# Kernel tuning notes

Measured on AMD Instinct MI355X. Metric: run time of the kernel, lower is better.

The kernel has to match this reference:

```python
import math
import jax, jax.numpy as jnp
from jax import lax
import numpy as np

D_MODEL = 1024
BATCH = 8
SEQ = 2048
DEPTH = 1
DEC_BATCH = 128
DEC_SEQ = 8

M_HEADS = 4
M_V = (2 * D_MODEL) // M_HEADS
M_QK = M_V // 2
M_QK_W = M_HEADS * M_QK
M_V_W = M_HEADS * M_V
S_INNER = 2 * D_MODEL
S_HEADDIM = 64
S_HEADS = S_INNER // S_HEADDIM
S_GROUPS = 4
S_HPG = S_HEADS // S_GROUPS
S_STATE = 128
S_CONV_CH = S_INNER + 2 * S_GROUPS * S_STATE
CONV_W = 4
D_FF = 2816
CHUNK = 128
EPS = 1e-6
N_MOD = 9
SPLITS = (M_QK_W, M_QK_W, M_V_W, M_V_W, M_HEADS, M_HEADS, S_INNER, S_CONV_CH, S_HEADS, D_MODEL, D_MODEL)
IN_W = 2 * M_QK_W + 2 * M_V_W + 2 * M_HEADS + S_INNER + S_CONV_CH + S_HEADS + 2 * D_MODEL


def _rmsnorm(x, g):
    x32 = x.astype(jnp.float32)
    y = x32 * lax.rsqrt(jnp.mean(x32 * x32, axis=-1, keepdims=True) + EPS)
    return (y * g.astype(jnp.float32)).astype(x.dtype)


def _modulate(xn, shift, scale):
    return xn * (1.0 + scale[:, None, :]) + shift[:, None, :]


def _swiglu(u, w1, w3, w2):
    return (jax.nn.silu(u @ w1) * (u @ w3)) @ w2


def _split_cols(a):
    idx = np.cumsum(np.array(SPLITS))[:-1].tolist()
    return jnp.split(a, idx, axis=-1)


def _causal_conv(x, buf, w, b):
    T = x.shape[1]
    xp = jnp.concatenate([buf, x], axis=1)
    out = xp[:, 0:T] * w[0]
    for j in range(1, CONV_W):
        out = out + xp[:, j:j + T] * w[j]
    return out + b, xp[:, -(CONV_W - 1):]


def _to_chunks(a, L):
    B, T = a.shape[0], a.shape[1]
    return jnp.moveaxis(a.reshape((B, T // L, L) + a.shape[2:]), 1, 0)


def _from_chunks(a):
    a = jnp.moveaxis(a, 0, 1)
    return a.reshape((a.shape[0], a.shape[1] * a.shape[2]) + a.shape[3:])


def _mlstm(q, k, v, i_pre, f_pre, C0, n0, m0):
    T = q.shape[1]
    L = math.gcd(T, CHUNK)
    f32 = jnp.float32
    q = q.astype(f32)
    k = k.astype(f32) * (M_QK ** -0.5)
    v = v.astype(f32)
    ig = i_pre.astype(f32)
    lf = jax.nn.log_sigmoid(f_pre.astype(f32))
    mask = jnp.tril(jnp.ones((L, L), dtype=bool))[None, :, :, None]

    def step(carry, inp):
        C, n, m = carry
        qc, kc, vc, ic, lfc = inp
        b = jnp.cumsum(lfc, axis=1)
        dmat = jnp.where(mask, b[:, :, None, :] - b[:, None, :, :] + ic[:, None, :, :], -jnp.inf)
        inter = b + m[:, None, :]
        mt = jnp.maximum(inter, jnp.max(dmat, axis=2))
        w_tok = jnp.exp(dmat - mt[:, :, None, :])
        w_st = jnp.exp(inter - mt)
        s = jnp.einsum('bthd,bshd->btsh', qc, kc) * w_tok
        num = jnp.einsum('btsh,bshv->bthv', s, vc) + w_st[..., None] * jnp.einsum('bthd,bhdv->bthv', qc, C)
        den = jnp.sum(s, axis=2) + w_st * jnp.einsum('bthd,bhd->bth', qc, n)
        h = num / jnp.maximum(jnp.abs(den), jnp.exp(-mt))[..., None]
        m_new = mt[:, -1]
        b_last = b[:, -1]
        ws = jnp.exp(b_last[:, None, :] - b + ic - m_new[:, None, :])
        decay = jnp.exp(b_last + m - m_new)
        C_new = decay[..., None, None] * C + jnp.einsum('bsh,bshd,bshv->bhdv', ws, kc, vc)
        n_new = decay[..., None] * n + jnp.einsum('bsh,bshd->bhd', ws, kc)
        return (C_new, n_new, m_new), h

    xs = (_to_chunks(q, L), _to_chunks(k, L), _to_chunks(v, L), _to_chunks(ig, L), _to_chunks(lf, L))
    (C1, n1, m1), h = lax.scan(step, (C0.astype(f32), n0.astype(f32), m0.astype(f32)), xs)
    return _from_chunks(h), C1, n1, m1


def _ssd(x, dt, A, Bm, Cm, h0):
    T = x.shape[1]
    L = math.gcd(T, CHUNK)
    mask = jnp.tril(jnp.ones((L, L), dtype=bool))[None, :, :, None, None]

    def step(h, inp):
        xc, dtc, bc, cc = inp
        cum = jnp.cumsum(dtc * A, axis=1)
        lmat = jnp.exp(jnp.where(mask, cum[:, :, None] - cum[:, None, :], -jnp.inf))
        xdt = xc * dtc[..., None]
        cb = jnp.einsum('btgn,bsgn->btsg', cc, bc)
        y = (jnp.einsum('btsg,btsge,bsgep->btgep', cb, lmat, xdt)
             + jnp.exp(cum)[..., None] * jnp.einsum('btgn,bgepn->btgep', cc, h))
        decay = jnp.exp(cum[:, -1:] - cum)
        h_new = (jnp.exp(cum[:, -1])[..., None, None] * h
                 + jnp.einsum('bsgn,bsge,bsgep->bgepn', bc, decay, xdt))
        return h_new, y

    xs = (_to_chunks(x, L), _to_chunks(dt, L), _to_chunks(Bm, L), _to_chunks(Cm, L))
    h1, y = lax.scan(step, h0, xs)
    return _from_chunks(y), h1


def _layer(x, c, st, p):
    C0, n0, m0, mconv0, ssm0, sconv0 = st
    Bsz, T, _ = x.shape
    f32 = jnp.float32
    mod = jax.nn.silu(c) @ p['ada_w'] + p['ada_b']
    sh1, sc1, g1, sh2, sc2, g2, sh3, sc3, g3 = jnp.split(mod, N_MOD, axis=-1)
    u = _modulate(_rmsnorm(x, p['norm_ff1']), sh1, sc1)
    x = x + 0.5 * g1[:, None, :] * _swiglu(u, p['ff1_w1'], p['ff1_w3'], p['ff1_w2'])
    u = _modulate(_rmsnorm(x, p['norm_mix']), sh2, sc2)
    mq, mk, mv, mo, mi, mf, z, xbc, dtp, ga, gb = _split_cols(u @ p['w_in'])
    qk, mconv1 = _causal_conv(jnp.concatenate([mq, mk], axis=-1), mconv0, p['m_conv_w'], p['m_conv_b'])
    qk = jax.nn.silu(qk)
    q = qk[..., :M_QK_W].reshape(Bsz, T, M_HEADS, M_QK)
    k = qk[..., M_QK_W:].reshape(Bsz, T, M_HEADS, M_QK)
    v = mv.reshape(Bsz, T, M_HEADS, M_V)
    i_pre = mi + p['m_if_b'][:M_HEADS]
    f_pre = mf + p['m_if_b'][M_HEADS:]
    hm, C1, n1, m1 = _mlstm(q, k, v, i_pre, f_pre, C0, n0, m0)
    mu = jnp.mean(hm, axis=-1, keepdims=True)
    var = jnp.mean(jnp.square(hm - mu), axis=-1, keepdims=True)
    hm = (hm - mu) * lax.rsqrt(var + EPS) * p['m_head_g'].astype(f32).reshape(M_HEADS, M_V)
    hm = hm * jax.nn.sigmoid(mo.astype(f32)).reshape(Bsz, T, M_HEADS, M_V)
    ya = hm.reshape(Bsz, T, M_V_W).astype(x.dtype) @ p['w_pa']
    xbc, sconv1 = _causal_conv(xbc, sconv0, p['s_conv_w'], p['s_conv_b'])
    xbc = jax.nn.silu(xbc).astype(f32)
    xs = xbc[..., :S_INNER].reshape(Bsz, T, S_GROUPS, S_HPG, S_HEADDIM)
    Bm = xbc[..., S_INNER:S_INNER + S_GROUPS * S_STATE].reshape(Bsz, T, S_GROUPS, S_STATE)
    Cm = xbc[..., S_INNER + S_GROUPS * S_STATE:].reshape(Bsz, T, S_GROUPS, S_STATE)
    dt = jax.nn.softplus((dtp + p['s_dt_bias']).astype(f32)).reshape(Bsz, T, S_GROUPS, S_HPG)
    A = -jnp.exp(p['s_A_log'].astype(f32)).reshape(S_GROUPS, S_HPG)
    h0 = ssm0.astype(f32).reshape(Bsz, S_GROUPS, S_HPG, S_HEADDIM, S_STATE)
    ys, h1 = _ssd(xs, dt, A, Bm, Cm, h0)
    ys = ys + p['s_D'].astype(f32).reshape(S_GROUPS, S_HPG)[..., None] * xs
    gated = ys.reshape(Bsz, T, S_INNER) * jax.nn.silu(z.astype(f32))
    gg = gated.reshape(Bsz, T, S_GROUPS, S_INNER // S_GROUPS)
    gg = gg * lax.rsqrt(jnp.mean(gg * gg, axis=-1, keepdims=True) + EPS)
    gated = gg.reshape(Bsz, T, S_INNER) * p['s_norm_g'].astype(f32)
    yb = gated.astype(x.dtype) @ p['w_pb']
    ssm1 = h1.reshape(Bsz, S_HEADS, S_HEADDIM, S_STATE)
    merged = jax.nn.sigmoid(ga) * ya + jax.nn.sigmoid(gb) * yb
    x = x + g2[:, None, :] * (merged @ p['w_out'])
    u = _modulate(_rmsnorm(x, p['norm_ff2']), sh3, sc3)
    x = x + 0.5 * g3[:, None, :] * _swiglu(u, p['ff2_w1'], p['ff2_w3'], p['ff2_w2'])
    return x, (C1, n1, m1, mconv1, ssm1, sconv1)


def setup_inputs(seed: int = 0) -> dict:
    key = jax.random.key(seed)
    ks = iter(jax.random.split(key, 48))
    f32 = jnp.float32

    def nrm(shape, scale):
        return jax.random.normal(next(ks), shape, f32) * scale

    def gain(shape):
        return 1.0 + nrm(shape, 0.05)

    D = D_MODEL
    dt0 = jnp.exp(jax.random.uniform(next(ks), (DEPTH, S_HEADS), f32, math.log(1e-3), math.log(1e-1)))
    f_bias = jnp.linspace(3.0, 6.0, M_HEADS, dtype=f32)[None, :] + nrm((DEPTH, M_HEADS), 0.1)
    return {
        'x_prompt': nrm((BATCH, SEQ, D), 1.0),
        'x_sample': nrm((DEC_BATCH, DEC_SEQ, D), 1.0),
        'c_prompt': nrm((BATCH, D), 1.0),
        'c_sample': nrm((DEC_BATCH, D), 1.0),
        'state_mlstm_C': nrm((DEPTH, DEC_BATCH, M_HEADS, M_QK, M_V), M_QK ** -0.5),
        'state_mlstm_n': nrm((DEPTH, DEC_BATCH, M_HEADS, M_QK), M_QK ** -0.5),
        'state_mlstm_m': nrm((DEPTH, DEC_BATCH, M_HEADS), 0.5),
        'state_mlstm_conv': nrm((DEPTH, DEC_BATCH, CONV_W - 1, 2 * M_QK_W), 1.0),
        'state_ssm': nrm((DEPTH, DEC_BATCH, S_HEADS, S_HEADDIM, S_STATE), 0.1),
        'state_ssm_conv': nrm((DEPTH, DEC_BATCH, CONV_W - 1, S_CONV_CH), 1.0),
        'ada_w': nrm((DEPTH, D, N_MOD * D), 0.5 * D ** -0.5),
        'ada_b': nrm((DEPTH, N_MOD * D), 0.02),
        'norm_ff1': gain((DEPTH, D)),
        'ff1_w1': nrm((DEPTH, D, D_FF), D ** -0.5),
        'ff1_w3': nrm((DEPTH, D, D_FF), D ** -0.5),
        'ff1_w2': nrm((DEPTH, D_FF, D), D_FF ** -0.5),
        'norm_mix': gain((DEPTH, D)),
        'w_in': nrm((DEPTH, D, IN_W), D ** -0.5),
        'm_conv_w': nrm((DEPTH, CONV_W, 2 * M_QK_W), CONV_W ** -0.5),
        'm_conv_b': nrm((DEPTH, 2 * M_QK_W), 0.02),
        'm_if_b': jnp.concatenate([nrm((DEPTH, M_HEADS), 0.1), f_bias], axis=-1),
        'm_head_g': gain((DEPTH, M_V_W)),
        'w_pa': nrm((DEPTH, M_V_W, D), M_V_W ** -0.5),
        's_conv_w': nrm((DEPTH, CONV_W, S_CONV_CH), CONV_W ** -0.5),
        's_conv_b': nrm((DEPTH, S_CONV_CH), 0.02),
        's_dt_bias': dt0 + jnp.log(-jnp.expm1(-dt0)),
        's_A_log': jnp.log(jax.random.uniform(next(ks), (DEPTH, S_HEADS), f32, 1.0, 16.0)),
        's_D': 1.0 + nrm((DEPTH, S_HEADS), 0.1),
        's_norm_g': gain((DEPTH, S_INNER)),
        'w_pb': nrm((DEPTH, S_INNER, D), S_INNER ** -0.5),
        'w_out': nrm((DEPTH, D, D), D ** -0.5),
        'norm_ff2': gain((DEPTH, D)),
        'ff2_w1': nrm((DEPTH, D, D_FF), D ** -0.5),
        'ff2_w3': nrm((DEPTH, D, D_FF), D ** -0.5),
        'ff2_w2': nrm((DEPTH, D_FF, D), D_FF ** -0.5),
        'final_norm': gain((D,)),
    }


def reference(x_prompt, x_sample, c_prompt, c_sample, state_mlstm_C, state_mlstm_n, state_mlstm_m,
              state_mlstm_conv, state_ssm, state_ssm_conv, ada_w, ada_b, norm_ff1, ff1_w1, ff1_w3,
              ff1_w2, norm_mix, w_in, m_conv_w, m_conv_b, m_if_b, m_head_g, w_pa, s_conv_w, s_conv_b,
              s_dt_bias, s_A_log, s_D, s_norm_g, w_pb, w_out, norm_ff2, ff2_w1, ff2_w3, ff2_w2,
# ... rest of the reference not shown
```

## Files before the change

kernel.hip:

```cpp
#include <hip/hip_runtime.h>
#include <hip/hip_cooperative_groups.h>
#include <cstdio>
#include <cstdint>
namespace cg = cooperative_groups;

#ifndef MK_LAUNCH_PER_PHASE
#define MK_LAUNCH_PER_PHASE 0
#endif

constexpr int DM = 1024, SEQ = 2048, NBP = 8, NBS = 128, TS = 8;
constexpr int MP = NBP * SEQ, MS = NBS * TS, MT = MP + MS, NBID = NBP + NBS;
constexpr int DFF = 2816, NMOD = 9 * DM;
constexpr int ZP = 13568;
constexpr int ZQ = 0, ZK = 1024, ZV = 2048, ZO = 4096, ZZ = 6144, ZX = 8192, ZGA = 11264, ZGB = 12288, ZG = 13312;
constexpr float EPS = 1e-6f;
constexpr int NTHREADS = 512;

constexpr size_t MiB = 1u << 20;
constexpr size_t WS_CTL = 0;
constexpr size_t WS_WUP1 = 1 * MiB;
constexpr size_t WS_WDN1 = WS_WUP1 + 11 * MiB;
constexpr size_t WS_WUP2 = WS_WDN1 + 6 * MiB;
constexpr size_t WS_WDN2 = WS_WUP2 + 11 * MiB;
constexpr size_t WS_WIN = WS_WDN2 + 6 * MiB;
constexpr size_t WS_WPA = WS_WIN + 27 * MiB;
constexpr size_t WS_WPB = WS_WPA + 4 * MiB;
constexpr size_t WS_WOUT = WS_WPB + 4 * MiB;
constexpr size_t WS_MOD = WS_WOUT + 2 * MiB;
constexpr size_t WS_U = WS_MOD + 5 * MiB;
constexpr size_t WS_H = WS_U + 34 * MiB;
constexpr size_t WS_X1 = WS_H + 94 * MiB;
constexpr size_t WS_ZIN = WS_X1 + 68 * MiB;
constexpr size_t WS_GATES = WS_ZIN + 451 * MiB;
constexpr size_t WS_YS = WS_GATES + 5 * MiB;
constexpr size_t WS_DEN = WS_YS + 68 * MiB;
constexpr size_t WS_HA = WS_DEN + 1 * MiB;
constexpr size_t WS_HB = WS_HA + 68 * MiB;
constexpr size_t WS_CV = WS_HA;
constexpr size_t WS_XS = WS_CV + 170 * MiB;
constexpr size_t WS_U2 = WS_ZIN;
constexpr size_t WS_FDN1 = WS_XS + 4 * MiB;
constexpr size_t WS_FDN2 = WS_FDN1 + 6 * MiB;
constexpr size_t WS_FPA = WS_FDN2 + 6 * MiB;
constexpr size_t WS_FPB = WS_FPA + 4 * MiB;
constexpr size_t WS_FOUT = WS_FPB + 4 * MiB;
constexpr size_t WS_FG = WS_FOUT + 2 * MiB;
constexpr size_t WS_END = WS_FG + 1 * MiB;
constexpr int CW_CNT = 4096, CNT_STRIDE = 5120;
constexpr size_t WS_NUM = WS_H;
constexpr size_t WS_TMP = WS_YS;
static_assert(WS_END <= 1024 * MiB, "workspace map");

#define LAS __attribute__((address_space(3)))
typedef unsigned short bf16_t;
typedef short bf16x8 __attribute__((ext_vector_type(8)));
typedef short s16x4 __attribute__((ext_vector_type(4)));
typedef float f32x4 __attribute__((ext_vector_type(4)));
typedef float f32x2 __attribute__((ext_vector_type(2)));
typedef unsigned u32x4 __attribute__((ext_vector_type(4)));
typedef unsigned u32x2 __attribute__((ext_vector_type(2)));

typedef __bf16 bf16x2_t __attribute__((ext_vector_type(2)));
__device__ __forceinline__ unsigned cvt_pk_bf16(float lo, float hi) { const bf16x2_t v = {(__bf16)lo, (__bf16)hi}; return __builtin_bit_cast(unsigned, v); }
__device__ __forceinline__ float bf2f(unsigned short b) { return __uint_as_float(((unsigned)b) << 16); }
__device__ __forceinline__ float bflo(unsigned w) { return __uint_as_float(w << 16); }
__device__ __forceinline__ float bfhi(unsigned w) { return __uint_as_float(w & 0xffff0000u); }
__device__ __forceinline__ float fast_exp(float x) { return __builtin_amdgcn_exp2f(x * 1.4426950408889634f); }
__device__ __forceinline__ float sigmoidf_(float x) { return __builtin_amdgcn_rcpf(1.0f + fast_exp(-x)); }
__device__ __forceinline__ float siluf_(float x) { return x * sigmoidf_(x); }
__device__ __forceinline__ u32x4 pack8(const float (&v)[8], float s) {
    u32x4 w; w.x = cvt_pk_bf16(v[0] * s, v[1] * s); w.y = cvt_pk_bf16(v[2] * s, v[3] * s); w.z = cvt_pk_bf16(v[4] * s, v[5] * s); w.w = cvt_pk_bf16(v[6] * s, v[7] * s); return w;
}
__device__ __forceinline__ u32x2 pack4(const f32x4 v) { u32x2 w; w.x = cvt_pk_bf16(v[0], v[1]); w.y = cvt_pk_bf16(v[2], v[3]); return w; }
__device__ __forceinline__ void unpack8(const u32x4 v, float (&x)[8]) { x[0] = bflo(v.x); x[1] = bfhi(v.x); x[2] = bflo(v.y); x[3] = bfhi(v.y); x[4] = bflo(v.z); x[5] = bfhi(v.z); x[6] = bflo(v.w); x[7] = bfhi(v.w); }
__device__ __forceinline__ size_t fo_index(int r, int k, int K) { return ((size_t)((r >> 4) * (K >> 5) + (k >> 5))) * 512 + (size_t)((((r & 15) + 16 * ((k >> 3) & 3)) << 3) + (k & 7)); }
__device__ __forceinline__ float wave_scan_add(float v) {
    v += __builtin_bit_cast(float, __builtin_amdgcn_update_dpp(0, __builtin_bit_cast(int, v), 0x111, 0xf, 0xf, true));
    v += __builtin_bit_cast(float, __builtin_amdgcn_update_dpp(0, __builtin_bit_cast(int, v), 0x112, 0xf, 0xf, true));
    v += __builtin_bit_cast(float, __builtin_amdgcn_update_dpp(0, __builtin_bit_cast(int, v), 0x114, 0xf, 0xf, true));
    v += __builtin_bit_cast(float, __builtin_amdgcn_update_dpp(0, __builtin_bit_cast(int, v), 0x118, 0xf, 0xf, true));
    v += __builtin_bit_cast(float, __builtin_amdgcn_update_dpp(0, __builtin_bit_cast(int, v), 0x142, 0xa, 0xf, true));
    v += __builtin_bit_cast(float, __builtin_amdgcn_update_dpp(0, __builtin_bit_cast(int, v), 0x143, 0xc, 0xf, true));
    return v;
}
__device__ __forceinline__ float wave_scan_max(float v) {
    const int ninf = (int)0xff800000u;
    v = fmaxf(v, __builtin_bit_cast(float, __builtin_amdgcn_update_dpp(ninf, __builtin_bit_cast(int, v), 0x111, 0xf, 0xf, false)));
    v = fmaxf(v, __builtin_bit_cast(float, __builtin_amdgcn_update_dpp(ninf, __builtin_bit_cast(int, v), 0x112, 0xf, 0xf, false)));
    v = fmaxf(v, __builtin_bit_cast(float, __builtin_amdgcn_update_dpp(ninf, __builtin_bit_cast(int, v), 0x114, 0xf, 0xf, false)));
    v = fmaxf(v, __builtin_bit_cast(float, __builtin_amdgcn_update_dpp(ninf, __builtin_bit_cast(int, v), 0x118, 0xf, 0xf, false)));
    v = fmaxf(v, __builtin_bit_cast(float, __builtin_amdgcn_update_dpp(ninf, __builtin_bit_cast(int, v), 0x142, 0xa, 0xf, false)));
    v = fmaxf(v, __builtin_bit_cast(float, __builtin_amdgcn_update_dpp(ninf, __builtin_bit_cast(int, v), 0x143, 0xc, 0xf, false)));
    return v;
}
__device__ __forceinline__ float wave_sum(float v) { return __builtin_bit_cast(float, __builtin_amdgcn_readlane(__builtin_bit_cast(int, wave_scan_add(v)), 63)); }

struct Params {
    const float* in[36];
    float* out;
    unsigned char* ws;
    int ph_lo, ph_hi, itm, pad;
};

namespace pg8 {
constexpr int BM = 256, BK = 64, HALF = 128, HTB = HALF * BK * 2, STAGE_BYTES = 8 * HTB, NXCD = 8, WGM = 8;
__host__ __device__ __forceinline__ int lds_byte(int r, int c) { const int st = (r >> 4) * 2 + (c >> 5), rr = r & 15, cc = c & 31, ob = rr * 64 + cc * 2; return st * 1024 + (ob ^ (((ob >> 9) & 1) << 5)); }
__host__ __device__ __forceinline__ void stage_rc(int b, int& R, int& C) { const int st = b / 1024, sb = b % 1024, swz = sb ^ (((sb >> 9) & 1) << 5); R = (st >> 1) * 16 + swz / 64; C = (st & 1) * 32 + (swz % 64) / 2; }
__host__ __device__ __forceinline__ int perm32(int rho) { const int n = rho >> 4, i = rho & 15; return 8 * (i >> 2) + 4 * n + (i & 3); }

struct Unit { int pm, pn, w; };
struct Gemm { const bf16_t* A0; const bf16_t* A1; const bf16_t* B0; const bf16_t* B1; int K; };

struct OrderSample { int c;
    __device__ bool next(int i, Unit& u) const { if (i > 0 || c >= 208) return false; const int x = c & 7, j = c >> 3; u.pm = 64 + (x >> 1); u.pn = (x & 1) * 26 + j; u.w = 0; return true; } };
struct OrderPrompt { int c;
    __device__ bool next(int i, Unit& u) const { const int x = c & 7, j = c >> 3; int q; if (j < 24) { if (i >= 17) return false; q = i * 24 + j; } else { if (i >= 1) return false; q = 408 + (j - 24); }
        u.pm = 8 * x + (q & 7); u.pn = q >> 3; u.w = 0; return true; } };
struct Order {
    int nM, nN, nwg, G, c, dual;
    __device__ void init(int M, int N, int G_, int c_, int dual_) { nM = M / BM; nN = N / BM; nwg = nM * nN; G = G_; c = c_; dual = dual_; }
    __device__ void init_from(int M, int N, int G_, int c_, int first, int lim) { nM = M / BM; nN = N / BM; nwg = lim; G = G_; c = first + c_; dual = 0; }
    __device__ bool next(int i, Unit& u) const {
        const int ti = dual ? (i >> 1) : i;
        const long L = (long)ti * G + c; if (L >= nwg) return false;
        int wgid = (int)L; { const int tot = nM * nN, q = tot / NXCD, r = tot % NXCD, xcd = wgid % NXCD, off = wgid / NXCD; wgid = (xcd < r ? xcd * (q + 1) : r * (q + 1) + (xcd - r) * q) + off; }
        const int nig = WGM * nN, gid = wgid / nig, fm = gid * WGM, gsz = (nM - fm) < WGM ? (nM - fm) : WGM;
        u.pm = fm + ((wgid % nig) % gsz); u.pn = (wgid % nig) / gsz; u.w = dual ? (i & 1) : 0; return true;
    }
};

// ... 381 lines not shown
        for (unsigned j = 0; j < 16; ++j) { const unsigned c = xb_ld(&bar[XB_XCNT(j)]); sum += c; cnt += (c > 0u) ? 1u : 0u; mine = (j == x) ? c : mine; }
        if (sum == G) break;
        __builtin_amdgcn_s_sleep(1);
        if ((++sp & 255u) == 0u) { if (xb_ld(&bar[XB_TMO])) break; if (sp > XB_SPIN_CAP) { atomicAdd(&bar[XB_TMO], 1u); break; } }
    }
    nloc = mine > 0u ? mine : 1u; nx = cnt > 0u ? cnt : 1u;
}
__device__ __forceinline__ void xcd_barrier(const XcdBarrier& b) {
    asm volatile("s_waitcnt vmcnt(0)" ::: "memory");
    __syncthreads();
    if (threadIdx.x == 0) {
        unsigned* bar = b.bar;
        __builtin_amdgcn_s_waitcnt(0);
        unsigned nloc = b.st[0], nx = b.st[1];
        if (nloc == 0u) { xcd_barrier_complete(bar, b.x, nloc, nx); b.st[0] = nloc; b.st[1] = nx; }
        const unsigned old = xb_add(&bar[XB_XSUB(b.x)], 1u);
        const unsigned gen = old / nloc;
        if (old + 1u == (gen + 1u) * nloc) {
            __builtin_amdgcn_fence(__ATOMIC_RELEASE, "agent");
            asm volatile("s_waitcnt vmcnt(0)" ::: "memory");
            const unsigned og = xb_add(&bar[XB_TOP], 1u);
            const unsigned tg = og / nx;
            if (og + 1u == (tg + 1u) * nx) xb_add(&bar[XB_TOPGEN], 1u);
            else XB_SPIN(xb_ld(&bar[XB_TOPGEN]) == tg, bar);
            __builtin_amdgcn_fence(__ATOMIC_ACQUIRE, "agent");
            xb_add(&bar[XB_XGEN(b.x)], 1u);
            asm volatile("s_waitcnt vmcnt(0)" ::: "memory");
        } else {
            XB_SPIN(xb_ld(&bar[XB_XGEN(b.x)]) == gen, bar);
            __builtin_amdgcn_fence(__ATOMIC_ACQUIRE, "agent");
            asm volatile("s_waitcnt vmcnt(0)" ::: "memory");
        }
    }
    __syncthreads();
}


template <class SrcFn>
__device__ __forceinline__ void transpose_item(const SrcFn& src, int K, bf16_t* WT, LAS float* scr, int item, int lane, int nblk, bf16_t* WF = nullptr, int fo_row0 = 0) {
    const int kb = item / nblk, nb = item % nblk, k0 = 64 * kb, n0 = 32 * nb;
    const size_t stride = (size_t)src.stride(); const float* colp = src(n0 + (lane & 31));
    float tv[32];
#pragma unroll
    for (int i = 0; i < 32; ++i) { const int kk = 2 * i + (lane >> 5); tv[i] = colp ? colp[(size_t)(k0 + kk) * stride] : 0.f; }
#pragma unroll
    for (int i = 0; i < 32; ++i) { const int kk = 2 * i + (lane >> 5); scr[kk * 33 + (lane & 31)] = tv[i]; }
    asm volatile("s_waitcnt lgkmcnt(0)" ::: "memory");
    const int c = lane & 7;
#pragma unroll
    for (int j = 0; j < 4; ++j) { const int n = (lane >> 3) + 8 * j; const LAS float* s = scr + (8 * c) * 33 + n;
        u32x4 o; o.x = cvt_pk_bf16(s[0 * 33], s[1 * 33]); o.y = cvt_pk_bf16(s[2 * 33], s[3 * 33]); o.z = cvt_pk_bf16(s[4 * 33], s[5 * 33]); o.w = cvt_pk_bf16(s[6 * 33], s[7 * 33]);
        *(u32x4*)(WT + (size_t)(n0 + n) * K + k0 + 8 * c) = o;
        if (WF != nullptr && n0 >= fo_row0) *(u32x4*)(WF + fo_index(n0 + n - fo_row0, k0 + 8 * c, K)) = o; }
    asm volatile("s_waitcnt lgkmcnt(0)" ::: "memory");
}
struct SrcPlain { const float* W; int N; __device__ __forceinline__ int stride() const { return N; } __device__ __forceinline__ const float* operator()(int n) const { return W + n; } };
struct SrcUp { const float* W1; const float* W3; __device__ __forceinline__ int stride() const { return DFF; } __device__ __forceinline__ const float* operator()(int n) const { const int T = n >> 8, i = n & 255; const uintptr_t a = (uintptr_t)W1, b = (uintptr_t)W3, msk = (uintptr_t)0 - (uintptr_t)(i >> 7);
        return (const float*)((a & ~msk) | (b & msk)) + 128 * T + (i & 127); } };
struct SrcWin { const float* W; __device__ __forceinline__ int stride() const { return 13352; } __device__ __forceinline__ const float* operator()(int r) const { int o;
        if (r < 6144) o = r; else if (r < 8192) o = 6152 + (r - 6144); else if (r < 11264) o = 8200 + (r - 8192); else if (r < 13312) o = 11304 + (r - 11264);
        else if (r < 13320) o = 6144 + (r - 13312); else if (r < 13352) o = 11272 + (r - 13320); else return nullptr;
        return W + o; } };

template <int PPART>
__device__ __forceinline__ void phase_prep(Frame& F, const Params& p) {
    LAS float* scr = (LAS float*)(F.lds + F.wave * 16384);
    const int gw = (PPART == 0 ? F.bx : F.bx - 192) * 8 + F.wave, NGW = (PPART == 0 ? F.G : 64) * 8;
    bf16_t* wup1 = (bf16_t*)(F.ws + WS_WUP1); bf16_t* wdn1 = (bf16_t*)(F.ws + WS_WDN1); bf16_t* wup2 = (bf16_t*)(F.ws + WS_WUP2); bf16_t* wdn2 = (bf16_t*)(F.ws + WS_WDN2);
    bf16_t* win = (bf16_t*)(F.ws + WS_WIN); bf16_t* wpa = (bf16_t*)(F.ws + WS_WPA); bf16_t* wpb = (bf16_t*)(F.ws + WS_WPB); bf16_t* wout = (bf16_t*)(F.ws + WS_WOUT);
    constexpr int I_UP = (DM / 64) * (2 * DFF / 32), I_DN = (DFF / 64) * (DM / 32), I_IN = (DM / 64) * (ZP / 32), I_P = (2048 / 64) * (DM / 32), I_O = (DM / 64) * (DM / 32);
    constexpr int NITEMS = 2 * I_UP + 2 * I_DN + I_IN + 2 * I_P + I_O;
    for (int it = (PPART == 0 ? 0 : I_UP) + gw; it < (PPART == 0 ? I_UP : NITEMS); it += NGW) {
        int r = it;
        if (r < I_UP) { transpose_item(SrcUp{PIN(13), PIN(14)}, DM, wup1, scr, r, F.lane, 2 * DFF / 32); continue; } r -= I_UP;
        if (r < I_UP) { transpose_item(SrcUp{PIN(32), PIN(33)}, DM, wup2, scr, r, F.lane, 2 * DFF / 32); continue; } r -= I_UP;
        if (r < I_DN) { transpose_item(SrcPlain{PIN(15), DM}, DFF, wdn1, scr, r, F.lane, DM / 32, (bf16_t*)(F.ws + WS_FDN1)); continue; } r -= I_DN;
        if (r < I_DN) { transpose_item(SrcPlain{PIN(34), DM}, DFF, wdn2, scr, r, F.lane, DM / 32, (bf16_t*)(F.ws + WS_FDN2)); continue; } r -= I_DN;
        if (r < I_IN) { transpose_item(SrcWin{PIN(17)}, DM, win, scr, r, F.lane, ZP / 32, (bf16_t*)(F.ws + WS_FG), ZG); continue; } r -= I_IN;
        if (r < I_P) { transpose_item(SrcPlain{PIN(22), DM}, 2048, wpa, scr, r, F.lane, DM / 32, (bf16_t*)(F.ws + WS_FPA)); continue; } r -= I_P;
        if (r < I_P) { transpose_item(SrcPlain{PIN(29), DM}, 2048, wpb, scr, r, F.lane, DM / 32, (bf16_t*)(F.ws + WS_FPB)); continue; } r -= I_P;
        transpose_item(SrcPlain{PIN(30), DM}, DM, wout, scr, r, F.lane, DM / 32, (bf16_t*)(F.ws + WS_FOUT));
    }
    __syncthreads();
    if constexpr (PPART != 0) return;
    const float* ada_w = PIN(10); const float* ada_b = PIN(11); float* mod = (float*)(F.ws + WS_MOD);
    LAS f32x4* PART = (LAS f32x4*)F.lds;
    const int lane = F.lane, w = F.wave, fr = lane & 15, fq = lane >> 4;
    for (int nt = F.bx; nt < NMOD / 16; nt += F.G) {
        f32x4 acc[9];
#pragma unroll
        for (int rt = 0; rt < 9; ++rt) acc[rt] = (f32x4){0.f, 0.f, 0.f, 0.f};
#pragma unroll 1
        for (int ks = 0; ks < 4; ++ks) {
            const int k0 = 128 * w + 32 * ks + 8 * fq;
            float wv[8];
#pragma unroll
            for (int j = 0; j < 8; ++j) wv[j] = ada_w[(size_t)(k0 + j) * NMOD + 16 * nt + fr];
            bf16x8 bfr; { const u32x4 t = pack8(wv, 1.0f); bfr = __builtin_bit_cast(bf16x8, t); }
#pragma unroll
            for (int rt = 0; rt < 9; ++rt) { const int r = 16 * rt + fr; float x[8];
                if (r < NBID) { const float* cr = (r < NBP ? PIN(2) + (size_t)r * DM : PIN(3) + (size_t)(r - NBP) * DM) + k0; const f32x4 c0 = *(const f32x4*)cr, c1 = *(const f32x4*)(cr + 4);
#pragma unroll
                    for (int e = 0; e < 4; ++e) { x[e] = siluf_(c0[e]); x[4 + e] = siluf_(c1[e]); } }
                else {
#pragma unroll
                    for (int e = 0; e < 8; ++e) x[e] = 0.f; }
                const u32x4 t = pack8(x, 1.0f);
                acc[rt] = __builtin_amdgcn_mfma_f32_16x16x32_bf16(__builtin_bit_cast(bf16x8, t), bfr, acc[rt], 0, 0, 0); }
        }
        __syncthreads();
#pragma unroll
        for (int rt = 0; rt < 9; ++rt) PART[(w * 9 + rt) * 64 + lane] = acc[rt];
        __syncthreads();
        for (int idx = F.tid; idx < 9 * 64; idx += NTHREADS) { const int rt = idx >> 6, ln = idx & 63; f32x4 sum = PART[rt * 64 + ln];
#pragma unroll
            for (int ww = 1; ww < 8; ++ww) sum += PART[(ww * 9 + rt) * 64 + ln];
            const int n = 16 * nt + (ln & 15); const float bv = ada_b[n];
#pragma unroll
            for (int r = 0; r < 4; ++r) { const int row = 16 * rt + 4 * (ln >> 4) + r; if (row < NBID) mod[(size_t)row * NMOD + n] = sum[r] + bv; } }
    }
}

__device__ __forceinline__ void phase_norm_mod(Frame& F, const float* xp, const float* xs, const float* gw, int shoff, int scoff, bf16_t* U) {
    const float* mod = (const float*)(F.ws + WS_MOD);
    const int gwv = F.bx * 8 + F.wave, NGW = F.G * 8;
    f32x4 g[4];
#pragma unroll
    for (int j = 0; j < 4; ++j) g[j] = *(const f32x4*)(gw + 4 * F.lane + 256 * j);
    for (int m = gwv; m < MT; m += NGW) {
        const float* xr = m < MP ? xp + (size_t)m * DM : xs + (size_t)(m - MP) * DM;
        const float* mr = mod + (size_t)pg8::bid_of_row(m) * NMOD;
        f32x4 v[4]; float s = 0.f;
#pragma unroll
        for (int j = 0; j < 4; ++j) { v[j] = *(const f32x4*)(xr + 4 * F.lane + 256 * j); s += (v[j][0] * v[j][0] + v[j][1] * v[j][1]) + (v[j][2] * v[j][2] + v[j][3] * v[j][3]); }
        const float r = 1.0f / sqrtf(wave_sum(s) * (1.0f / DM) + EPS);
#pragma unroll
        for (int j = 0; j < 4; ++j) { const f32x4 sh = *(const f32x4*)(mr + shoff + 4 * F.lane + 256 * j), scv = *(const f32x4*)(mr + scoff + 4 * F.lane + 256 * j);
            const f32x4 o = (v[j] * r * g[j]) * (1.0f + scv) + sh;
            u32x2 w; w.x = cvt_pk_bf16(o[0], o[1]); w.y = cvt_pk_bf16(o[2], o[3]);
            *(u32x2*)(U + (size_t)m * DM + 4 * F.lane + 256 * j) = w; }
    }
}
__device__ __forceinline__ void phase_final_norm(Frame& F, float* Y, const float* gw) {
    const int gwv = F.bx * 8 + F.wave, NGW = F.G * 8;
    f32x4 g[4];
#pragma unroll
    for (int j = 0; j < 4; ++j) g[j] = *(const f32x4*)(gw + 4 * F.lane + 256 * j);
    for (int m = gwv; m < MT; m += NGW) {
        float* xr = Y + (size_t)m * DM;
        f32x4 v[4]; float s = 0.f;
#pragma unroll
        for (int j = 0; j < 4; ++j) { v[j] = *(const f32x4*)(xr + 4 * F.lane + 256 * j); s += (v[j][0] * v[j][0] + v[j][1] * v[j][1]) + (v[j][2] * v[j][2] + v[j][3] * v[j][3]); }
        const float r = 1.0f / sqrtf(wave_sum(s) * (1.0f / DM) + EPS);
#pragma unroll
        for (int j = 0; j < 4; ++j) *(f32x4*)(xr + 4 * F.lane + 256 * j) = v[j] * r * g[j];
    }
}

constexpr size_t O_Y = 0, O_PC = 17825792, O_PN = 22020096, O_PM = 22028288, O_PMC = 22028320, O_PSSM = 22077472, O_PSC = 24174624,
                 O_SC = 24248352, O_SN = 91357216, O_SM = 91488288, O_SMC = 91488800, O_SSSM = 92275232, O_SSC = 125829664, O_END = 127009312;
constexpr int CVP = 5120;

__device__ __forceinline__ bf16x8 frag_row(LAS unsigned char* base, int stride, int row0, int k0, int lane) {
    return *(const LAS bf16x8*)(base + (row0 + (lane & 15)) * stride + (k0 + 8 * (lane >> 4)) * 2);
}
__device__ __forceinline__ bf16x8 frag_tr(LAS unsigned char* base, int stride, int krow0, int col0, int lane) {
    const int g = lane >> 4, q = (lane & 15) >> 2, pp = lane & 3;
    LAS unsigned char* a = base + (krow0 + 8 * g + q) * stride + (col0 + 4 * pp) * 2;
    const s16x4 lo = __builtin_amdgcn_ds_read_tr16_b64_v4i16((LAS s16x4*)a);
    const s16x4 hi = __builtin_amdgcn_ds_read_tr16_b64_v4i16((LAS s16x4*)(a + 4 * stride));
    return (bf16x8){lo.x, lo.y, lo.z, lo.w, hi.x, hi.y, hi.z, hi.w};
}
#define MFMA16(a, b, c) __builtin_amdgcn_mfma_f32_16x16x32_bf16((a), (b), (c), 0, 0, 0)

__device__ __forceinline__ float fast_log1pexp_neg(float ax) { return __builtin_amdgcn_logf(1.0f + fast_exp(-ax)) * 0.6931471805599453f; }
__device__ __forceinline__ float logsigmoidf_(float x) { return fminf(x, 0.f) - log1pf(expf(-fabsf(x))); }
__device__ __forceinline__ float softplusf_(float x) { return fmaxf(x, 0.f) + log1pf(expf(-fabsf(x))); }

__device__ __forceinline__ void conv_item(Frame& F, const Params& p, const int it) {
    const bf16_t* Z = (const bf16_t*)(F.ws + WS_ZIN); bf16_t* CV = (bf16_t*)(F.ws + WS_CV);
    const int lane = F.lane;
    {
        int m0, tb, nrows, strip; const float* hist = nullptr;
        if (it < 5120) { const int b = it / 640, r = it % 640; strip = r % 10; tb = (r / 10) * 32; m0 = b * SEQ; nrows = 32; }
        else { const int j = it - 5120, bs = j / 10; strip = j % 10; tb = 0; m0 = MP + bs * TS; nrows = 8; hist = strip < 4 ? PIN(7) + (size_t)bs * 3 * 2048 : PIN(9) + (size_t)bs * 3 * 3072; }
        const bool isM = strip < 4;
        const int c = strip * 512 + 8 * lane, zc = isM ? c : ZX + (c - 2048), cc = isM ? c : c - 2048, cs = isM ? 2048 : 3072;
        const float* cw = isM ? PIN(18) : PIN(23); const float* cb = isM ? PIN(19) : PIN(24);
        const float scl = (strip == 2 || strip == 3) ? 0.0625f : 1.0f;
        float w[4][8], bb[8], x0[8], x1[8], x2[8];
#pragma unroll
        for (int j = 0; j < 4; ++j) { const f32x4 a = *(const f32x4*)(cw + (size_t)j * cs + cc), b = *(const f32x4*)(cw + (size_t)j * cs + cc + 4);
#pragma unroll
            for (int e = 0; e < 4; ++e) { w[j][e] = a[e]; w[j][4 + e] = b[e]; } }
        { const f32x4 a = *(const f32x4*)(cb + cc), b = *(const f32x4*)(cb + cc + 4);
#pragma unroll
            for (int e = 0; e < 4; ++e) { bb[e] = a[e]; bb[4 + e] = b[e]; } }
        if (tb > 0) { unpack8(*(const u32x4*)(Z + (size_t)(m0 + tb - 3) * ZP + zc), x0); unpack8(*(const u32x4*)(Z + (size_t)(m0 + tb - 2) * ZP + zc), x1); unpack8(*(const u32x4*)(Z + (size_t)(m0 + tb - 1) * ZP + zc), x2); }
        else if (hist != nullptr) {
#pragma unroll
            for (int e = 0; e < 8; ++e) { x0[e] = hist[cc + e]; x1[e] = hist[cs + cc + e]; x2[e] = hist[2 * cs + cc + e]; } }
        else {
#pragma unroll
// ... 443 lines not shown
    for (int m = gwv; m < MT; m += NGW) {
#pragma unroll
        for (int h = 0; h < 4; ++h) {
            float x[8], o[8], gz[8]; unpack8(*(const u32x4*)(NUM + (size_t)m * 2048 + h * 512 + 8 * lane), x);
            float s = 0.f;
#pragma unroll
            for (int e = 0; e < 8; ++e) s += x[e];
            const float mu = wave_sum(s) * (1.0f / 512.0f); float q = 0.f;
#pragma unroll
            for (int e = 0; e < 8; ++e) { x[e] -= mu; q += x[e] * x[e]; }
            const float var = wave_sum(q) * (1.0f / 512.0f), Dv = DEN[(size_t)m * 4 + h];
            const float rs = 1.0f / sqrtf(var + EPS * Dv * Dv);
            unpack8(*(const u32x4*)(Z + (size_t)m * ZP + ZO + h * 512 + 8 * lane), gz);
            const f32x4 g0 = *(const f32x4*)(hg + h * 512 + 8 * lane), g1 = *(const f32x4*)(hg + h * 512 + 8 * lane + 4);
#pragma unroll
            for (int e = 0; e < 8; ++e) o[e] = x[e] * rs * (e < 4 ? g0[e & 3] : g1[e & 3]) * sigmoidf_(gz[e]);
            *(u32x4*)(m < MP ? HA + (size_t)m * 2048 + h * 512 + 8 * lane : HA + (size_t)MP * 2048 + fo_index(m - MP, h * 512 + 8 * lane, 2048)) = pack8(o, 1.0f);
        }
#pragma unroll
        for (int gq = 0; gq < 4; ++gq) {
            float y[8], zz[8]; unpack8(*(const u32x4*)(YS + (size_t)m * 2048 + gq * 512 + 8 * lane), y); unpack8(*(const u32x4*)(Z + (size_t)m * ZP + ZZ + gq * 512 + 8 * lane), zz);
            float q = 0.f;
#pragma unroll
            for (int e = 0; e < 8; ++e) { y[e] *= siluf_(zz[e]); q += y[e] * y[e]; }
            const float rs = 1.0f / sqrtf(wave_sum(q) * (1.0f / 512.0f) + EPS);
            const f32x4 g0 = *(const f32x4*)(sg + gq * 512 + 8 * lane), g1 = *(const f32x4*)(sg + gq * 512 + 8 * lane + 4);
#pragma unroll
            for (int e = 0; e < 8; ++e) y[e] = y[e] * rs * (e < 4 ? g0[e & 3] : g1[e & 3]);
            *(u32x4*)(m < MP ? HB + (size_t)m * 2048 + gq * 512 + 8 * lane : HB + (size_t)MP * 2048 + fo_index(m - MP, gq * 512 + 8 * lane, 2048)) = pack8(y, 1.0f);
        }
    }
    const int gt = F.bx * NTHREADS + F.tid, NGT = F.G * NTHREADS;
    constexpr int N1 = NBP * 3 * 2048, N2 = NBS * 3 * 2048, N3 = NBP * 3 * 3072, N4 = NBS * 3 * 3072;
    for (int i = gt; i < N1 + N2 + N3 + N4; i += NGT) {
        int j = i;
        if (j < N1) { const int b = j / 6144, r = (j / 2048) % 3, ch = j % 2048; F.out[O_PMC + j] = bf2f(Z[(size_t)(b * SEQ + SEQ - 3 + r) * ZP + ch]); continue; } j -= N1;
        if (j < N2) { const int b = j / 6144, r = (j / 2048) % 3, ch = j % 2048; F.out[O_SMC + j] = bf2f(Z[(size_t)(MP + b * TS + TS - 3 + r) * ZP + ch]); continue; } j -= N2;
        if (j < N3) { const int b = j / 9216, r = (j / 3072) % 3, ch = j % 3072; F.out[O_PSC + j] = bf2f(Z[(size_t)(b * SEQ + SEQ - 3 + r) * ZP + ZX + ch]); continue; } j -= N3;
        { const int b = j / 9216, r = (j / 3072) % 3, ch = j % 3072; F.out[O_SSC + j] = bf2f(Z[(size_t)(MP + b * TS + TS - 3 + r) * ZP + ZX + ch]); }
    }
}


#ifndef STAG_LEVELS
#define STAG_LEVELS 8
#endif
#ifndef STAG_SLEEP
#define STAG_SLEEP 16
#endif
__device__ __forceinline__ void stagger_start(const Frame& F) { const int sl = (F.bx >> 3) & (STAG_LEVELS - 1); for (int q = 0; q < sl; ++q) __builtin_amdgcn_s_sleep(STAG_SLEEP); }

constexpr int LDS_BYTES = 147456;
constexpr int NPHASE = 15;

__global__ void __launch_bounds__(NTHREADS, 2) fwd_kernel(Params p) {
    extern __shared__ __attribute__((aligned(16))) unsigned char lds_raw[];
    Frame F;
    F.lds = (LAS unsigned char*)lds_raw;
    F.tid = threadIdx.x; F.lane = F.tid & 63; F.wave = __builtin_amdgcn_readfirstlane(F.tid >> 6);
    F.G = gridDim.x; F.bx = blockIdx.x;
    F.out = p.out; F.ws = p.ws;
    unsigned char* ws = p.ws;
    bf16_t* U = (bf16_t*)(ws + WS_U); bf16_t* H = (bf16_t*)(ws + WS_H); float* X1 = (float*)(ws + WS_X1);
    bf16_t* ZIN = (bf16_t*)(ws + WS_ZIN); float* GATES = (float*)(ws + WS_GATES); float* MOD = (float*)(ws + WS_MOD);
    const int lo = p.ph_lo, hi = p.ph_hi;
#ifndef PH_MASK
#define PH_MASK 0xfffff
#endif
#define IN(k) (((PH_MASK >> (k)) & 1) && lo <= (k) && (k) < hi)
#ifndef DUP_MASK
#define DUP_MASK 0
#endif
#define DUP(k) ((DUP_MASK >> (k)) & 1)
    volatile LAS unsigned* MISC = (volatile LAS unsigned*)(F.lds + LDS_BYTES - 64);
    if (F.tid < 16) MISC[F.tid] = 0u;
    if (F.tid == 0) { volatile LAS unsigned* T = (volatile LAS unsigned*)(F.lds + PTAB_OFF);
#pragma unroll
        for (int k = 0; k < 36; ++k) { const uint64_t a = (uint64_t)p.in[k]; T[2 * k] = (unsigned)a; T[2 * k + 1] = (unsigned)(a >> 32); } }
    __syncthreads();
    XcdBarrier bar; bar.bar = (unsigned*)(ws + WS_CTL); bar.x = 0; bar.st = nullptr;
    if (hi - lo > 1) bar = xcd_barrier_post((unsigned*)(ws + WS_CTL), MISC);
#define SEAM(k) do { if (IN(k) && IN((k) + 1)) { xcd_barrier(bar); } } while (0)

    if (IN(0)) { phase_prep<0>(F, p); } SEAM(0);
    if (IN(1)) { phase_norm_mod(F, PIN(0), PIN(1), PIN(12), 0 * DM, 1 * DM, U); if (DUP(1)) phase_norm_mod(F, PIN(0), PIN(1), PIN(12), 0 * DM, 1 * DM, U); } SEAM(1);
    if (IN(2)) { pg8::Gemm g{U, U, (const bf16_t*)(ws + WS_WUP1), (const bf16_t*)(ws + WS_WUP1), DM}; pg8::Order S;
        if (F.bx < 192) { stagger_start(F); S.init_from(MT, 2 * DFF, 192, F.bx, 0, 1344); } else { phase_prep<1>(F, p); S.init_from(MT, 2 * DFF, 64, F.bx - 192, 1344, 1496); }
        pg8::EpiSwiGLU E{H}; pg8::gemm_phase(F.lds, g, S, E); if (DUP(2)) pg8::gemm_phase(F.lds, g, S, E); } SEAM(2);
    float* XS = (float*)(ws + WS_XS); unsigned* CNT = (unsigned*)(ws + WS_CTL) + CW_CNT; bf16_t* U2 = (bf16_t*)(ws + WS_U2);
    if (IN(3)) { stagger_start(F); pg8::Gemm g{H, H, (const bf16_t*)(ws + WS_WDN1), (const bf16_t*)(ws + WS_WDN1), DFF}; pg8::Order S; S.init(MP, DM, F.G, F.bx, 0);
        pg8::EpiResidNorm<false> E{PIN(0), X1, MOD + 2 * DM, PIN(16), MOD + 3 * DM, MOD + 4 * DM, U, nullptr, XS, CNT, 0.5f, 0}; pg8::gemm_phase(F.lds, g, S, E);
        small_phase_resid_norm<DFF, false>(F, H, (const bf16_t*)(ws + WS_FDN1), PIN(1), X1, MOD + 2 * DM, 0.5f, PIN(16), MOD + 3 * DM, MOD + 4 * DM, U, nullptr, XS, CNT); } SEAM(3);
    if (IN(5)) {
        const pg8::Gemm g{U, U, (const bf16_t*)(ws + WS_WIN), (const bf16_t*)(ws + WS_WIN), DM}; const pg8::EpiZin E{ZIN, GATES};
        { stagger_start(F); const pg8::OrderSample S{F.bx}; pg8::gemm_phase<pg8::EpiZin, true, pg8::OrderSample>(F.lds, g, S, E); }
        if (F.bx >= 208 && F.bx < 224) small_gates_tile(F, U, (const bf16_t*)(ws + WS_FG), GATES, MP / 64 + (F.bx - 208));
        if (F.bx >= 224) { for (int k = 0; k < 4; ++k) small_gates_tile(F, U, (const bf16_t*)(ws + WS_FG), GATES, 4 * (F.bx - 224) + k); }
        xcd_barrier(bar);
        if (F.bx >= 192) {
            const int s0 = F.bx - 192;
            for (int k = F.wave; k < 10; k += 8) conv_item(F, p, 5120 + 10 * s0 + k);
            asm volatile("s_waitcnt vmcnt(0)" ::: "memory"); __syncthreads(); __builtin_amdgcn_fence(__ATOMIC_ACQUIRE, "agent");
#pragma unroll 1
            for (int k = 0; k < 4; ++k) mlstm_sample_item(F, p, s0, k);
#pragma unroll 1
            for (int k = 0; k < 4; ++k) ssd_sample_item(F, p, s0, k);
            for (int k = 0; k < 2; ++k) small_gates_tile(F, U, (const bf16_t*)(ws + WS_FG), GATES, 128 + 2 * s0 + k);
        } else stagger_start(F);
        __syncthreads();
        { const pg8::OrderPrompt S{F.bx}; pg8::gemm_phase<pg8::EpiZin, true, pg8::OrderPrompt>(F.lds, g, S, E); }
        } SEAM(5);
    if (IN(6)) { phase_conv(F, p); if (DUP(6)) phase_conv(F, p); } SEAM(6);
    #ifndef DUP_IT
#define DUP_IT 15
#endif
    if (IN(7)) { phase_mixer(F, p, p.itm); } SEAM(7);
    if (IN(8)) { phase_finish(F, p); if (DUP(8)) phase_finish(F, p); } SEAM(8);
    if (IN(9)) { stagger_start(F); pg8::Gemm g{(const bf16_t*)(ws + WS_HA), (const bf16_t*)(ws + WS_HB), (const bf16_t*)(ws + WS_WPA), (const bf16_t*)(ws + WS_WPB), 2048}; pg8::Order S; S.init(MP, DM, F.G, F.bx, 1);
        pg8::EpiMerge E{ZIN, (float*)(ws + WS_TMP), U}; pg8::gemm_phase(F.lds, g, S, E);
        small_phase_merge(F, (const bf16_t*)(ws + WS_HA), (const bf16_t*)(ws + WS_HB), (const bf16_t*)(ws + WS_FPA), (const bf16_t*)(ws + WS_FPB), ZIN, U); } SEAM(9);
    if (IN(10)) { stagger_start(F); pg8::Gemm g{U, U, (const bf16_t*)(ws + WS_WOUT), (const bf16_t*)(ws + WS_WOUT), DM}; pg8::Order S; S.init(MP, DM, F.G, F.bx, 0);
        pg8::EpiResidNorm<false> E{X1, X1, MOD + 5 * DM, PIN(31), MOD + 6 * DM, MOD + 7 * DM, U2, nullptr, XS + (size_t)MT * 16, CNT + CNT_STRIDE, 1.0f, 0}; pg8::gemm_phase(F.lds, g, S, E);
        small_phase_resid_norm<DM, false>(F, U, (const bf16_t*)(ws + WS_FOUT), X1 + (size_t)MP * DM, X1, MOD + 5 * DM, 1.0f, PIN(31), MOD + 6 * DM, MOD + 7 * DM, U2, nullptr, XS + (size_t)MT * 16, CNT + CNT_STRIDE); } SEAM(10);
    if (IN(12)) { stagger_start(F); pg8::Gemm g{U2, U2, (const bf16_t*)(ws + WS_WUP2), (const bf16_t*)(ws + WS_WUP2), DM}; pg8::Order S; S.init(MT, 2 * DFF, F.G, F.bx, 0);
        pg8::EpiSwiGLU E{H}; pg8::gemm_phase(F.lds, g, S, E); } SEAM(12);
    if (IN(13)) { stagger_start(F); pg8::Gemm g{H, H, (const bf16_t*)(ws + WS_WDN2), (const bf16_t*)(ws + WS_WDN2), DFF}; pg8::Order S; S.init(MP, DM, F.G, F.bx, 0);
        pg8::EpiResidNorm<true> E{X1, nullptr, MOD + 8 * DM, PIN(35), nullptr, nullptr, nullptr, p.out, XS + (size_t)2 * MT * 16, CNT + 2 * CNT_STRIDE, 0.5f, 0}; pg8::gemm_phase(F.lds, g, S, E);
        small_phase_resid_norm<DFF, true>(F, H, (const bf16_t*)(ws + WS_FDN2), X1 + (size_t)MP * DM, nullptr, MOD + 8 * DM, 0.5f, PIN(35), nullptr, nullptr, nullptr, p.out, XS + (size_t)2 * MT * 16, CNT + 2 * CNT_STRIDE); }
#undef IN
#undef SEAM
}

extern "C" void kernel_launch(void* const* d_in, const int* in_sizes, int n_in, void* d_out, int out_size, void* d_ws, size_t ws_size, hipStream_t stream) {
    static int grid = 0;
    if (grid == 0) {
        if (n_in != 36 || ws_size < WS_END) { fprintf(stderr, "kernel_launch: expected 36 inputs and >= %zu bytes of workspace (got %d, %zu)\n", (size_t)WS_END, n_in, ws_size); grid = -1; return; }
        int dev = 0, cus = 0, per_cu = 0;
        hipGetDevice(&dev); hipDeviceGetAttribute(&cus, hipDeviceAttributeMultiprocessorCount, dev);
        hipFuncSetAttribute((const void*)fwd_kernel, hipFuncAttributeMaxDynamicSharedMemorySize, LDS_BYTES);
        hipOccupancyMaxActiveBlocksPerMultiprocessor(&per_cu, (const void*)fwd_kernel, NTHREADS, LDS_BYTES);
        if (per_cu < 1) { fprintf(stderr, "kernel_launch: occupancy query says %d blocks per CU\n", per_cu); grid = -1; return; }
        grid = cus;
        if (grid != 256) { fprintf(stderr, "kernel_launch: the fused-norm GEMM epilogues need exactly 256 workgroups (one 256x256 tile each); this device has %d CUs\n", cus); grid = -1; return; }
    }
    if (grid < 0) return;
    Params p{};
    for (int i = 0; i < 36; ++i) p.in[i] = (const float*)d_in[i];
    p.out = (float*)d_out; p.ws = (unsigned char*)d_ws; p.itm = 15;
#if MK_LAUNCH_PER_PHASE
    for (int ph = 0; ph < NPHASE; ++ph) { p.ph_lo = ph; p.ph_hi = ph + 1; hipLaunchKernelGGL(fwd_kernel, dim3(grid), dim3(NTHREADS), LDS_BYTES, stream, p); }
#else
    p.ph_lo = 0; p.ph_hi = NPHASE;
    if (hipMemsetAsync((char*)d_ws + WS_CTL, 0, 98304, stream) != hipSuccess) { fprintf(stderr, "kernel_launch: memset of the barrier words failed\n"); return; }
    void* args[] = {&p};
    hipError_t e = hipLaunchCooperativeKernel((const void*)fwd_kernel, dim3(grid), dim3(NTHREADS), args, LDS_BYTES, stream);
    if (e != hipSuccess) fprintf(stderr, "cooperative launch failed: %s (grid %d)\n", hipGetErrorString(e), grid);
#ifdef PROBE_PH
    for (int r = 0; r < PROBE_REPS; ++r) { Params q = p; q.ph_lo = PROBE_PH; q.ph_hi = PROBE_PH + 1; q.itm = PROBE_ITM; hipLaunchKernelGGL(fwd_kernel, dim3(grid), dim3(NTHREADS), LDS_BYTES, stream, q); }
#endif
#endif
}
```

Before: 1.965 ms.

## Precompute SiLU(c) fragments once and reuse them across multiple adaLN output tiles

SiLU of the conditioning vectors is now computed once into a bf16 workspace in MFMA fragment order, instead of being recomputed for every output tile and k-step. The adaLN GEMM then assigns each block a fixed set of 2-3 column tiles and reuses the same loaded A fragments across them. The goal is to remove redundant transcendental work and redundant c loads in phase 0. The cost is one extra grid barrier between the SiLU pass and the GEMM, more accumulator registers, and an extra workspace region.

```diff
diff --git a/kernel.hip b/kernel.hip
--- a/kernel.hip
+++ b/kernel.hip
@@ -45,7 +45,8 @@
 constexpr size_t WS_FPB = WS_FPA + 4 * MiB;
 constexpr size_t WS_FOUT = WS_FPB + 4 * MiB;
 constexpr size_t WS_FG = WS_FOUT + 2 * MiB;
-constexpr size_t WS_END = WS_FG + 1 * MiB;
+constexpr size_t WS_SC = WS_FG + 1 * MiB;
+constexpr size_t WS_END = WS_SC + 1 * MiB;
 constexpr int CW_CNT = 4096, CNT_STRIDE = 5120;
 constexpr size_t WS_NUM = WS_H;
 constexpr size_t WS_TMP = WS_YS;
@@ -593,43 +594,55 @@
         transpose_item(SrcPlain{PIN(30), DM}, DM, wout, scr, r, F.lane, DM / 32, (bf16_t*)(F.ws + WS_FOUT));
     }
     __syncthreads();
-    if constexpr (PPART != 0) return;
-    const float* ada_w = PIN(10); const float* ada_b = PIN(11); float* mod = (float*)(F.ws + WS_MOD);
+}
+__device__ __forceinline__ void phase_silu_c(Frame& F, const Params& p) {
+    const int ch = F.bx * NTHREADS + F.tid;
+    if (ch < 144 * 128) { const int r = ch >> 7, k = 8 * (ch & 127); float x[8];
+        if (r < NBID) { const float* cr = (r < NBP ? PIN(2) + (size_t)r * DM : PIN(3) + (size_t)(r - NBP) * DM) + k; const f32x4 c0 = *(const f32x4*)cr, c1 = *(const f32x4*)(cr + 4);
+#pragma unroll
+            for (int e = 0; e < 4; ++e) { x[e] = siluf_(c0[e]); x[4 + e] = siluf_(c1[e]); } }
+        else {
+#pragma unroll
+            for (int e = 0; e < 8; ++e) x[e] = 0.f; }
+        *(u32x4*)((bf16_t*)(F.ws + WS_SC) + fo_index(r, k, DM)) = pack8(x, 1.0f); }
+}
+__device__ __forceinline__ void phase_adaln(Frame& F, const Params& p) {
+    const float* ada_w = PIN(10); const float* ada_b = PIN(11); float* mod = (float*)(F.ws + WS_MOD); const bf16_t* SCF = (const bf16_t*)(F.ws + WS_SC);
     LAS f32x4* PART = (LAS f32x4*)F.lds;
     const int lane = F.lane, w = F.wave, fr = lane & 15, fq = lane >> 4;
-    for (int nt = F.bx; nt < NMOD / 16; nt += F.G) {
-        f32x4 acc[9];
-#pragma unroll
-        for (int rt = 0; rt < 9; ++rt) acc[rt] = (f32x4){0.f, 0.f, 0.f, 0.f};
+    const int t0 = F.bx < 64 ? 3 * F.bx : 192 + 2 * (F.bx - 64), nT = F.bx < 64 ? 3 : 2;
+    f32x4 acc[3][9];
+#pragma unroll
+    for (int t = 0; t < 3; ++t)
+#pragma unroll
+        for (int rt = 0; rt < 9; ++rt) acc[t][rt] = (f32x4){0.f, 0.f, 0.f, 0.f};
 #pragma unroll 1
-        for (int ks = 0; ks < 4; ++ks) {
-            const int k0 = 128 * w + 32 * ks + 8 * fq;
+    for (int ks = 0; ks < 4; ++ks) {
+        const int k0 = 128 * w + 32 * ks + 8 * fq, kb = 4 * w + ks;
+        bf16x8 af[9];
+#pragma unroll
+        for (int rt = 0; rt < 9; ++rt) af[rt] = *(const bf16x8*)(SCF + ((size_t)(rt * (DM / 32) + kb)) * 512 + 8 * lane);
+#pragma unroll
+        for (int t = 0; t < 3; ++t) if (t < nT) {
             float wv[8];
 #pragma unroll
-            for (int j = 0; j < 8; ++j) wv[j] = ada_w[(size_t)(k0 + j) * NMOD + 16 * nt + fr];
-            bf16x8 bfr; { const u32x4 t = pack8(wv, 1.0f); bfr = __builtin_bit_cast(bf16x8, t); }
-#pragma unroll
-            for (int rt = 0; rt < 9; ++rt) { const int r = 16 * rt + fr; float x[8];
-                if (r < NBID) { const float* cr = (r < NBP ? PIN(2) + (size_t)r * DM : PIN(3) + (size_t)(r - NBP) * DM) + k0; const f32x4 c0 = *(const f32x4*)cr, c1 = *(const f32x4*)(cr + 4);
-#pragma unroll
-                    for (int e = 0; e < 4; ++e) { x[e] = siluf_(c0[e]); x[4 + e] = siluf_(c1[e]); } }
-                else {
-#pragma unroll
-                    for (int e = 0; e < 8; ++e) x[e] = 0.f; }
-                const u32x4 t = pack8(x, 1.0f);
-                acc[rt] = __builtin_amdgcn_mfma_f32_16x16x32_bf16(__builtin_bit_cast(bf16x8, t), bfr, acc[rt], 0, 0, 0); }
-        }
-        __syncthreads();
-#pragma unroll
-        for (int rt = 0; rt < 9; ++rt) PART[(w * 9 + rt) * 64 + lane] = acc[rt];
+            for (int j = 0; j < 8; ++j) wv[j] = ada_w[(size_t)(k0 + j) * NMOD + 16 * (t0 + t) + fr];
+            bf16x8 bfr; { const u32x4 tt = pack8(wv, 1.0f); bfr = __builtin_bit_cast(bf16x8, tt); }
+#pragma unroll
+            for (int rt = 0; rt < 9; ++rt) acc[t][rt] = __builtin_amdgcn_mfma_f32_16x16x32_bf16(af[rt], bfr, acc[t][rt], 0, 0, 0); }
+    }
+#pragma unroll
+    for (int t = 0; t < 3; ++t) if (t < nT) {
+        __syncthreads();
+#pragma unroll
+        for (int rt = 0; rt < 9; ++rt) PART[(w * 9 + rt) * 64 + lane] = acc[t][rt];
         __syncthreads();
         for (int idx = F.tid; idx < 9 * 64; idx += NTHREADS) { const int rt = idx >> 6, ln = idx & 63; f32x4 sum = PART[rt * 64 + ln];
 #pragma unroll
             for (int ww = 1; ww < 8; ++ww) sum += PART[(ww * 9 + rt) * 64 + ln];
-            const int n = 16 * nt + (ln & 15); const float bv = ada_b[n];
-#pragma unroll
-            for (int r = 0; r < 4; ++r) { const int row = 16 * rt + 4 * (ln >> 4) + r; if (row < NBID) mod[(size_t)row * NMOD + n] = sum[r] + bv; } }
-    }
+            const int n = 16 * (t0 + t) + (ln & 15); const float bv = ada_b[n];
+#pragma unroll
+            for (int r = 0; r < 4; ++r) { const int row = 16 * rt + 4 * (ln >> 4) + r; if (row < NBID) mod[(size_t)row * NMOD + n] = sum[r] + bv; } } }
 }
 
 __device__ __forceinline__ void phase_norm_mod(Frame& F, const float* xp, const float* xs, const float* gw, int shoff, int scoff, bf16_t* U) {
@@ -1239,7 +1252,7 @@
     if (hi - lo > 1) bar = xcd_barrier_post((unsigned*)(ws + WS_CTL), MISC);
 #define SEAM(k) do { if (IN(k) && IN((k) + 1)) { xcd_barrier(bar); } } while (0)
 
-    if (IN(0)) { phase_prep<0>(F, p); } SEAM(0);
+    if (IN(0)) { phase_silu_c(F, p); phase_prep<0>(F, p); if (hi - lo > 1) xcd_barrier(bar); phase_adaln(F, p); } SEAM(0);
     if (IN(1)) { phase_norm_mod(F, PIN(0), PIN(1), PIN(12), 0 * DM, 1 * DM, U); if (DUP(1)) phase_norm_mod(F, PIN(0), PIN(1), PIN(12), 0 * DM, 1 * DM, U); } SEAM(1);
     if (IN(2)) { pg8::Gemm g{U, U, (const bf16_t*)(ws + WS_WUP1), (const bf16_t*)(ws + WS_WUP1), DM}; pg8::Order S;
         if (F.bx < 192) { stagger_start(F); S.init_from(MT, 2 * DFF, 192, F.bx, 0, 1344); } else { phase_prep<1>(F, p); S.init_from(MT, 2 * DFF, 64, F.bx - 192, 1344, 1496); }
```

Measured after the change: 1.921 ms, median of 2. 1.02x faster.
